# Performance work log

Measured on AMD Instinct MI355X. Metric: run time of the kernel, lower is better.

## Reference

```python
import math
import jax, jax.numpy as jnp
from jax import lax

D_MODEL = 2048
BATCH = 2
SEQ = 16384
DEPTH = 1

CHUNK = 64
N_PREV_CHUNKS = 8
BAND = (N_PREV_CHUNKS + 1) * CHUNK
ATTN_HEADS = 8
ATTN_HEAD_DIM = 128
ATTN_WIDTH = ATTN_HEADS * ATTN_HEAD_DIM
REL_CLIP = 128
SSM_WIDTH = D_MODEL // 2
SSM_GROUP = 16
SSM_GROUPS = SSM_WIDTH // SSM_GROUP
SSM_STATE = 64
DT_MIN = 0.001
DT_MAX = 0.1
IN_SPLITS = (ATTN_WIDTH, 2 * ATTN_WIDTH, 3 * ATTN_WIDTH, 3 * ATTN_WIDTH + SSM_WIDTH,
             3 * ATTN_WIDTH + SSM_WIDTH + D_MODEL)
IN_WIDTH = 3 * ATTN_WIDTH + SSM_WIDTH + 2 * D_MODEL
PEER_HEADS = 8
PEER_NKEYS = 128
PEER_EXPERTS = PEER_NKEYS * PEER_NKEYS
PEER_HALF = 128
PEER_QDIM = 2 * PEER_HALF
PEER_TOPK = 16
PEER_BLOCK = 128
PLE_DIM = 256
LN_EPS = 1e-5


def layer_norm(x, g, b):
    xf = x.astype(jnp.float32)
    mu = jnp.mean(xf, axis=-1, keepdims=True)
    var = jnp.mean(jnp.square(xf - mu), axis=-1, keepdims=True)
    y = (xf - mu) * lax.rsqrt(var + LN_EPS)
    return (y * g + b).astype(x.dtype)


def rms_norm(x, g):
    xf = x.astype(jnp.float32)
    y = xf * lax.rsqrt(jnp.mean(jnp.square(xf), axis=-1, keepdims=True) + LN_EPS)
    return (y * g).astype(x.dtype)


def chunk_attention(q, k, v, rel_bias):
    b, s, h, dh = q.shape
    nc = s // CHUNK
    pad = N_PREV_CHUNKS * CHUNK
    kp = jnp.pad(k, ((0, 0), (pad, 0), (0, 0), (0, 0)))
    vp = jnp.pad(v, ((0, 0), (pad, 0), (0, 0), (0, 0)))
    q_pos = jnp.arange(CHUNK)
    k_pos = jnp.arange(BAND)
    rel = (pad + q_pos)[:, None] - k_pos[None, :]
    rel_idx = jnp.clip(rel, -REL_CLIP, REL_CLIP) + REL_CLIP
    bias = rel_bias[:, rel_idx].astype(jnp.float32)
    scale = dh ** -0.5
    qc = q.reshape(b, nc, CHUNK, h, dh).transpose(1, 0, 2, 3, 4)

    def one_chunk(args):
        c, qb = args
        start = c * CHUNK
        kb = lax.dynamic_slice_in_dim(kp, start, BAND, axis=1)
        vb = lax.dynamic_slice_in_dim(vp, start, BAND, axis=1)
        sc = jnp.einsum('bqhd,bkhd->bhqk', qb, kb).astype(jnp.float32) * scale + bias
        valid = (start - pad + k_pos) >= 0
        sc = jnp.where(valid, sc, -1e30)
        w = jax.nn.softmax(sc, axis=-1).astype(vb.dtype)
        return jnp.einsum('bhqk,bkhd->bqhd', w, vb)

    out = lax.map(one_chunk, (jnp.arange(nc), qc))
    return out.transpose(1, 0, 2, 3, 4).reshape(b, s, h * dh)


def _complex_affine_combine(e1, e2):
    a1r, a1i, b1r, b1i = e1
    a2r, a2i, b2r, b2i = e2
    ar = a1r * a2r - a1i * a2i
    ai = a1r * a2i + a1i * a2r
    br = a2r * b1r - a2i * b1i + b2r
    bi = a2r * b1i + a2i * b1r + b2i
    return (ar, ai, br, bi)


def s5_scan(u, lam_re, lam_im, log_dt, b_re, b_im, c_re, c_im, d_skip):
    s = u.shape[1]
    lr = lam_re.astype(jnp.float32)
    li = lam_im.astype(jnp.float32)
    dt = jnp.exp(log_dt.astype(jnp.float32))[:, None]
    mag = jnp.exp(lr * dt)
    ab_re = mag * jnp.cos(li * dt)
    ab_im = mag * jnp.sin(li * dt)
    nr = ab_re - 1.0
    ni = ab_im
    den = lr * lr + li * li
    f_re = (nr * lr + ni * li) / den
    f_im = (ni * lr - nr * li) / den
    br = b_re.astype(jnp.float32)
    bi = b_im.astype(jnp.float32)
    bb_re = f_re[..., None] * br - f_im[..., None] * bi
    bb_im = f_re[..., None] * bi + f_im[..., None] * br
    uf = u.astype(jnp.float32)
    bu_re = jnp.einsum('bsgh,gph->bsgp', uf, bb_re)
    bu_im = jnp.einsum('bsgh,gph->bsgp', uf, bb_im)
    g, p_dim = ab_re.shape
    a_re = jnp.broadcast_to(ab_re, (1, s, g, p_dim))
    a_im = jnp.broadcast_to(ab_im, (1, s, g, p_dim))
    _, _, h_re, h_im = lax.associative_scan(
        _complex_affine_combine, (a_re, a_im, bu_re, bu_im), axis=1)
    y = (jnp.einsum('ghp,bsgp->bsgh', c_re.astype(jnp.float32), h_re)
         - jnp.einsum('ghp,bsgp->bsgh', c_im.astype(jnp.float32), h_im)
         + d_skip.astype(jnp.float32) * uf)
    return y.astype(u.dtype)


def mixer(h, w_in, rel_bias, lam_re, lam_im, log_dt, b_re, b_im, c_re, c_im, d_skip,
          w_ssm_glu, w_attn_up, w_ssm_up, w_out):
    b, s, _ = h.shape
    z = h @ w_in
    q, k, v, u, g_attn, g_ssm = jnp.split(z, IN_SPLITS, axis=-1)
    hd = (b, s, ATTN_HEADS, ATTN_HEAD_DIM)
    y_attn = chunk_attention(q.reshape(hd), k.reshape(hd), v.reshape(hd), rel_bias)
    y_ssm = s5_scan(u.reshape(b, s, SSM_GROUPS, SSM_GROUP), lam_re, lam_im, log_dt,
                    b_re, b_im, c_re, c_im, d_skip).reshape(b, s, SSM_WIDTH)
    y_ssm = jax.nn.gelu(y_ssm)
    y_ssm = y_ssm * jax.nn.sigmoid(y_ssm @ w_ssm_glu)
    merged = (jax.nn.sigmoid(g_attn) * (y_attn @ w_attn_up)
              + jax.nn.sigmoid(g_ssm) * (y_ssm @ w_ssm_up))
    return merged @ w_out


def peer_ffn(h, w_q, sub_keys, u_table, v_table):
    b, s, d = h.shape
    q = (h @ w_q).reshape(b, s, PEER_HEADS, 2, PEER_HALF)
    sc = jnp.einsum('bsrch,rckh->bsrck', q, sub_keys).astype(jnp.float32)
    v_half, i_half = lax.top_k(sc, PEER_TOPK)
    cand = v_half[..., 0, :, None] + v_half[..., 1, None, :]
    cand_idx = i_half[..., 0, :, None] * PEER_NKEYS + i_half[..., 1, None, :]
    cand = cand.reshape(b, s, PEER_HEADS, PEER_TOPK * PEER_TOPK)
    cand_idx = cand_idx.reshape(b, s, PEER_HEADS, PEER_TOPK * PEER_TOPK)
    top_sc, pos = lax.top_k(cand, PEER_TOPK)
    experts = jnp.take_along_axis(cand_idx, pos, axis=-1)
    gates = jax.nn.softmax(top_sc, axis=-1)
    nb = s // PEER_BLOCK
    hb = h.reshape(b, nb, PEER_BLOCK, d).transpose(1, 0, 2, 3)
    eb = experts.reshape(b, nb, PEER_BLOCK, PEER_HEADS, PEER_TOPK).transpose(1, 0, 2, 3, 4)
    gb = gates.reshape(b, nb, PEER_BLOCK, PEER_HEADS, PEER_TOPK).transpose(1, 0, 2, 3, 4)

    def apply_block(args):
        hk, ek, gk = args
        u = u_table[ek]
        act = jax.nn.gelu(jnp.einsum('btd,btrkd->btrk', hk, u).astype(jnp.float32))
        w = (gk * act).astype(hk.dtype)
        return jnp.einsum('btrk,btrkd->btd', w, v_table[ek])

    y = lax.map(apply_block, (hb, eb, gb))
    return y.transpose(1, 0, 2, 3).reshape(b, s, d)


def setup_inputs(seed: int = 0) -> dict:
    key = jax.random.key(seed)
    ks = jax.random.split(key, 32)
    f32 = jnp.float32
    beta = (8.0 * DEPTH) ** -0.25
    nrm = lambda k, shape, sc: jax.random.normal(k, shape, f32) * sc
    L = DEPTH
    lam_im0 = jnp.broadcast_to(math.pi * jnp.arange(SSM_STATE, dtype=f32), (L, SSM_GROUPS, SSM_STATE))
    return {
        "x": nrm(ks[0], (BATCH, SEQ, D_MODEL), 1.0),
        "p": nrm(ks[1], (DEPTH, BATCH, SEQ, PLE_DIM), 1.0),
        "ln_in_g": 1.0 + nrm(ks[2], (D_MODEL,), 0.02),
        "ln_in_b": nrm(ks[3], (D_MODEL,), 0.02),
        "w_in": nrm(ks[4], (L, D_MODEL, IN_WIDTH), D_MODEL ** -0.5),
        "attn_rel_bias": nrm(ks[5], (L, ATTN_HEADS, 2 * REL_CLIP + 1), 0.1),
        "ssm_lam_re": -0.5 + nrm(ks[6], (L, SSM_GROUPS, SSM_STATE), 0.01),
        "ssm_lam_im": lam_im0 + nrm(ks[7], (L, SSM_GROUPS, SSM_STATE), 0.01),
        "ssm_log_dt": jax.random.uniform(ks[8], (L, SSM_GROUPS), f32,
                                         math.log(DT_MIN), math.log(DT_MAX)),
        "ssm_b_re": nrm(ks[9], (L, SSM_GROUPS, SSM_STATE, SSM_GROUP), (2 * SSM_GROUP) ** -0.5),
        "ssm_b_im": nrm(ks[10], (L, SSM_GROUPS, SSM_STATE, SSM_GROUP), (2 * SSM_GROUP) ** -0.5),
        "ssm_c_re": nrm(ks[11], (L, SSM_GROUPS, SSM_GROUP, SSM_STATE), SSM_STATE ** -0.5),
        "ssm_c_im": nrm(ks[12], (L, SSM_GROUPS, SSM_GROUP, SSM_STATE), SSM_STATE ** -0.5),
        "ssm_d": nrm(ks[13], (L, SSM_GROUPS, SSM_GROUP), 1.0),
        "w_ssm_glu": nrm(ks[14], (L, SSM_WIDTH, SSM_WIDTH), SSM_WIDTH ** -0.5),
        "w_attn_up": nrm(ks[15], (L, ATTN_WIDTH, D_MODEL), ATTN_WIDTH ** -0.5),
        "w_ssm_up": nrm(ks[16], (L, SSM_WIDTH, D_MODEL), SSM_WIDTH ** -0.5),
        "w_mix_out": nrm(ks[17], (L, D_MODEL, D_MODEL), beta * D_MODEL ** -0.5),
        "ln1_g": 1.0 + nrm(ks[18], (L, D_MODEL), 0.02),
        "ln1_b": nrm(ks[19], (L, D_MODEL), 0.02),
        "w_peer_q": nrm(ks[20], (L, D_MODEL, PEER_HEADS * PEER_QDIM), D_MODEL ** -0.5),
        "peer_sub_keys": nrm(ks[21], (L, PEER_HEADS, 2, PEER_NKEYS, PEER_HALF), PEER_HALF ** -0.5),
        "peer_u": nrm(ks[22], (L, PEER_EXPERTS, D_MODEL), D_MODEL ** -0.5),
        "peer_v": nrm(ks[23], (L, PEER_EXPERTS, D_MODEL), beta * PEER_HEADS ** -0.5),
        "ple_w_in": nrm(ks[24], (L, PLE_DIM, D_MODEL), PLE_DIM ** -0.5),
        "ple_norm_g": 1.0 + nrm(ks[25], (L, D_MODEL), 0.02),
        "ple_w_gate": nrm(ks[26], (L, D_MODEL, D_MODEL), D_MODEL ** -0.5),
        "ln2_g": 1.0 + nrm(ks[27], (L, D_MODEL), 0.02),
        "ln2_b": nrm(ks[28], (L, D_MODEL), 0.02),
    }


def reference(x, p, ln_in_g, ln_in_b, w_in, attn_rel_bias, ssm_lam_re, ssm_lam_im, ssm_log_dt,
              ssm_b_re, ssm_b_im, ssm_c_re, ssm_c_im, ssm_d, w_ssm_glu, w_attn_up, w_ssm_up,
              w_mix_out, ln1_g, ln1_b, w_peer_q, peer_sub_keys, peer_u, peer_v, ple_w_in,
              ple_norm_g, ple_w_gate, ln2_g, ln2_b):
    alpha = (2.0 * DEPTH) ** 0.25
    h = layer_norm(x, ln_in_g, ln_in_b)
    for i in range(DEPTH):
        mix = mixer(h, w_in[i], attn_rel_bias[i], ssm_lam_re[i], ssm_lam_im[i], ssm_log_dt[i],
                    ssm_b_re[i], ssm_b_im[i], ssm_c_re[i], ssm_c_im[i], ssm_d[i],
                    w_ssm_glu[i], w_attn_up[i], w_ssm_up[i], w_mix_out[i])
        h = layer_norm(alpha * h + mix, ln1_g[i], ln1_b[i])
        ple = rms_norm(p[i] @ ple_w_in[i], ple_norm_g[i]) * jax.nn.sigmoid(h @ ple_w_gate[i])
        ffn = peer_ffn(h, w_peer_q[i], peer_sub_keys[i], peer_u[i], peer_v[i])
        h = layer_norm(alpha * h + ffn + ple, ln2_g[i], ln2_b[i])
    return h
```

## Files before the change

kernel.hip:

```cpp
#include <hip/hip_runtime.h>
#include <hip/hip_bf16.h>
#include <hip/hip_cooperative_groups.h>
#include <cstdio>
namespace cg = cooperative_groups;

#ifndef MULTI
#define MULTI 0
#endif

typedef unsigned short u16;
using bf16x8 = __attribute__((ext_vector_type(8))) short;
using f32x4 = __attribute__((ext_vector_type(4))) float;

constexpr int T_ = 32768;
constexpr int S_ = 16384;
constexpr int D_ = 2048;
constexpr int SSM_L = 128;
constexpr int SSM_NC = S_ / SSM_L;
constexpr float ALPHA = 1.189207115002721f;
constexpr size_t MB = 1024ull * 1024ull;

constexpr size_t O_WIN = 0 * MB, O_WGLU = 32 * MB, O_WAU = 34 * MB, O_WSU = 38 * MB, O_WOUT = 42 * MB,
                 O_WPQ = 50 * MB, O_WPG = 58 * MB, O_WPIN = 66 * MB, O_SK = 67 * MB, O_BCAT = 67 * MB + 512 * 1024,
                 O_CCAT = 68 * MB, O_LAM = 68 * MB + 256 * 1024, O_UB = 70 * MB, O_VB = 134 * MB, O_SBUF = 198 * MB,
                 O_H = 206 * MB, O_Q = 334 * MB, O_K = 398 * MB, O_VT = 462 * MB, O_U2 = 526 * MB, O_G = 590 * MB,
                 O_YA = 846 * MB, O_YS = 910 * MB, O_PB = 974 * MB;
constexpr size_t O_YG = O_VT, O_MERGED = O_Q, O_PRE1 = O_G, O_PQ = O_Q, O_SG = O_VT, O_E = O_G,
                 O_HV = O_G + 128 * MB, O_HI = O_G + 160 * MB, O_EXP = O_G + 192 * MB, O_GATE = O_G + 208 * MB;

struct Params {
  const float *x, *p, *ln_in_g, *ln_in_b, *w_in, *rel_bias, *lam_re, *lam_im, *log_dt, *b_re, *b_im, *c_re, *c_im,
      *ssm_d, *w_glu, *w_au, *w_su, *w_out, *ln1_g, *ln1_b, *w_pq, *sub_keys, *peer_u, *peer_v, *ple_w_in, *ple_g,
      *ple_w_gate, *ln2_g, *ln2_b;
  float* out;
  char* ws;
};

__device__ __forceinline__ int tidx() { int t = threadIdx.x; asm volatile("" : "+v"(t)); return t; }
__device__ __forceinline__ u16 f2bf(float f) {
  unsigned u = __float_as_uint(f);
  u += 0x7fffu + ((u >> 16) & 1u);
  return (u16)(u >> 16);
}
__device__ __forceinline__ float bf2f(u16 h) { return __uint_as_float(((unsigned)h) << 16); }
typedef __bf16 hwbf16x2 __attribute__((ext_vector_type(2)));
typedef float hwf32x2 __attribute__((ext_vector_type(2)));
__device__ __forceinline__ unsigned pack2(float a, float b) {
  hwf32x2 v = {a, b};
  hwbf16x2 r = __builtin_convertvector(v, hwbf16x2);
  return *(unsigned*)&r;
}
__device__ __forceinline__ float lo2f(unsigned u) { return __uint_as_float(u << 16); }
__device__ __forceinline__ float hi2f(unsigned u) { return __uint_as_float(u & 0xffff0000u); }
__device__ __forceinline__ float sigmoidf_(float x) { return __builtin_amdgcn_rcpf(1.f + __expf(-x)); }
__device__ __forceinline__ float gelu_tanh(float x) {
  float u = 0.7978845608028654f * (x + 0.044715f * x * x * x);
  float t = 1.f - 2.f * __builtin_amdgcn_rcpf(1.f + __expf(2.f * u));
  return 0.5f * x * (1.f + t);
}
__device__ __forceinline__ float wave_sum(float v) {
#pragma unroll
  for (int o = 32; o >= 1; o >>= 1) v += __shfl_xor(v, o);
  return v;
}
__device__ __forceinline__ void store_bf4(u16* dst, float a, float b, float c, float d) {
  uint2 v; v.x = pack2(a, b); v.y = pack2(c, d);
  *(uint2*)dst = v;
}

__device__ __forceinline__ void gemm_kloop(f32x4 (&acc)[4][4], const u16* __restrict__ A, int lda,
                                           const u16* __restrict__ Bt, int ldb, int K, u16* lds) {
// ... 61 lines not shown
  for (int i = 0; i < 2; ++i)
    __builtin_amdgcn_global_load_lds((const unsigned*)(gb + (size_t)(64 * i) * ldb), (unsigned*)(lw + 8192 + i * 2048), 16, 0, 0);
  __syncthreads();
  const int co = (lq ^ ((0x78 >> (2 * ((lr >> 2) & 3))) & 3)) * 8;
  for (int kt = 0; kt < nk; ++kt) {
    if (kt + 1 < nk) {
      u16* lw2 = lw + ((kt + 1) & 1) * 12288;
#pragma unroll
      for (int i = 0; i < 4; ++i)
        __builtin_amdgcn_global_load_lds((const unsigned*)(ga + (size_t)(64 * i) * lda + (kt + 1) * 32), (unsigned*)(lw2 + i * 2048), 16, 0, 0);
#pragma unroll
      for (int i = 0; i < 2; ++i)
        __builtin_amdgcn_global_load_lds((const unsigned*)(gb + (size_t)(64 * i) * ldb + (kt + 1) * 32), (unsigned*)(lw2 + 8192 + i * 2048), 16, 0, 0);
    }
    const u16* sa = lds + (kt & 1) * 12288;
    const u16* sb = sa + 8192;
    bf16x8 af[4];
#pragma unroll
    for (int mi = 0; mi < 4; ++mi) af[mi] = *(const bf16x8*)(sa + (wid * 64 + mi * 16 + lr) * 32 + co);
#pragma unroll
    for (int nh = 0; nh < 2; ++nh) {
      bf16x8 bfr[4];
#pragma unroll
      for (int ni = 0; ni < 4; ++ni) bfr[ni] = *(const bf16x8*)(sb + ((nh * 4 + ni) * 16 + lr) * 32 + co);
#pragma unroll
      for (int mi = 0; mi < 4; ++mi)
#pragma unroll
        for (int ni = 0; ni < 4; ++ni)
          acc[mi][nh * 4 + ni] = __builtin_amdgcn_mfma_f32_16x16x32_bf16(bfr[ni], af[mi], acc[mi][nh * 4 + ni], 0, 0, 0);
    }
    __syncthreads();
  }
}

#define ZERO_ACC8(acc)                                  \
  _Pragma("unroll") for (int _a = 0; _a < 4; ++_a)      \
  _Pragma("unroll") for (int _b = 0; _b < 8; ++_b) acc[_a][_b] = f32x4{0.f, 0.f, 0.f, 0.f};

#define FOR_TILES_XCD(t, ntiles) \
  for (int _k = 0, t = (bid & 7) * (nb >> 3) + (bid >> 3); t < (ntiles); ++_k, t = ((_k * 8 + (bid & 7)) * (nb >> 3)) + (bid >> 3))

#define EPI_COORDS                                                             \
  const int lane = tidx() & 63, wid = tidx() >> 6, wm = wid >> 1, wn = wid & 1; \
  const int lr = lane & 15, lq = lane >> 4;

__device__ void tconv_tile(const float* __restrict__ W, int K, int N, u16* __restrict__ Wt, int tile, float* lds) {
  const int tid = tidx();
  const int ntn = N >> 6;
  const int kt = tile / ntn, nt = tile % ntn;
  const int c4 = (tid & 15) * 4;
#pragma unroll
  for (int i = 0; i < 4; ++i) {
    int r = (tid >> 4) + 16 * i;
    float4 v = *(const float4*)(W + (size_t)(kt * 64 + r) * N + nt * 64 + c4);
    lds[r * 65 + c4 + 0] = v.x; lds[r * 65 + c4 + 1] = v.y; lds[r * 65 + c4 + 2] = v.z; lds[r * 65 + c4 + 3] = v.w;
  }
  __syncthreads();
  const int n = tid >> 2, kseg = (tid & 3) * 16;
  unsigned o[8];
#pragma unroll
  for (int j = 0; j < 8; ++j) o[j] = pack2(lds[(kseg + 2 * j) * 65 + n], lds[(kseg + 2 * j + 1) * 65 + n]);
  u16* dst = Wt + (size_t)(nt * 64 + n) * K + kt * 64 + kseg;
  *(uint4*)dst = uint4{o[0], o[1], o[2], o[3]};
  *(uint4*)(dst + 8) = uint4{o[4], o[5], o[6], o[7]};
  __syncthreads();
}
// ... 106 lines not shown
  lam[1 * 4096 + i] = (float)ai;
  lam[2 * 4096 + i] = (float)pr;
  lam[3 * 4096 + i] = (float)pi;
}

__device__ void phase0(const Params& P, int bid, int nb, u16* lds) {
  const size_t gtid = (size_t)bid * 256 + tidx(), nth = (size_t)nb * 256;
#define TCONV(wp, KK, NN, OFF) \
  for (int t = bid; t < ((KK) >> 6) * ((NN) >> 6); t += nb) tconv_tile(wp, KK, NN, (u16*)(P.ws + OFF), t, (float*)lds);
  TCONV(P.w_in, 2048, 8192, O_WIN)
  TCONV(P.w_glu, 1024, 1024, O_WGLU)
  TCONV(P.w_au, 1024, 2048, O_WAU)
  TCONV(P.w_su, 1024, 2048, O_WSU)
  TCONV(P.w_out, 2048, 2048, O_WOUT)
  TCONV(P.w_pq, 2048, 2048, O_WPQ)
  TCONV(P.ple_w_gate, 2048, 2048, O_WPG)
  TCONV(P.ple_w_in, 256, 2048, O_WPIN)
  conv_fp8_rows(P.peer_u, (unsigned char*)(P.ws + O_U8), (float*)(P.ws + O_RSU), bid * 4 + (tidx() >> 6), nb * 4);
  conv_fp8_rows(P.peer_v, (unsigned char*)(P.ws + O_V8), (float*)(P.ws + O_RSV), bid * 4 + (tidx() >> 6), nb * 4);
  conv_linear(P.sub_keys, (u16*)(P.ws + O_SK), (size_t)16 * 128 * 128 / 8, gtid, nth);
  conv_linear(P.p, (u16*)(P.ws + O_PB), (size_t)T_ * 256 / 8, gtid, nth);
  for (size_t i = gtid; i < 4096; i += nth) ssm_consts(P, (int)i);
  ln_rows(P.x, P.ln_in_g, P.ln_in_b, (u16*)(P.ws + O_H), bid * 4 + (tidx() >> 6), nb * 4);
}

__device__ void phase1(const Params& P, int bid, int nb, u16* lds) {
  const u16* H = (const u16*)(P.ws + O_H);
  const u16* W = (const u16*)(P.ws + O_WIN);
  u16* Q = (u16*)(P.ws + O_Q);
  u16* Kb = (u16*)(P.ws + O_K);
  u16* Vt = (u16*)(P.ws + O_VT);
  u16* U2 = (u16*)(P.ws + O_U2);
  u16* G = (u16*)(P.ws + O_G);
  EPI_COORDS
  const int ntiles = 128 * 64;
  for (int t = bid, rnd = 0; t < ntiles; t += nb, ++rnd) {
    const int mt = t >> 6, nt = (t & 7) + 8 * ((((t >> 3) & 7) + rnd) & 7);
    f32x4 acc[4][8];
    ZERO_ACC8(acc)
    gemm_kloop2(acc, H + (size_t)mt * 256 * D_, D_, W + (size_t)nt * 128 * D_, D_, D_, lds);
    const int region = nt >> 3;
#pragma unroll
    for (int mi = 0; mi < 4; ++mi) {
      const int m = mt * 256 + wid * 64 + mi * 16 + lr;
#pragma unroll
      for (int ni = 0; ni < 8; ++ni) {
        const int n = nt * 128 + ni * 16 + lq * 4;
        f32x4 a = acc[mi][ni];
        if (region == 0) {
          const float sc = 0.08838834764831845f;
          store_bf4(Q + (size_t)m * 1024 + n, a[0] * sc, a[1] * sc, a[2] * sc, a[3] * sc);
        } else if (region == 1) {
          store_bf4(Kb + (size_t)m * 1024 + (n - 1024), a[0], a[1], a[2], a[3]);
        } else if (region == 2) {
          const int b = m >> 14, tt = m & (S_ - 1);
#pragma unroll
          for (int j = 0; j < 4; ++j) Vt[((size_t)(b * 1024 + (n - 2048 + j))) * S_ + tt] = f2bf(a[j]);
        } else if (region == 3) {
          store_bf4(U2 + (size_t)m * 1024 + (n - 3072), a[0], a[1], a[2], a[3]);
        } else {
          store_bf4(G + (size_t)m * 4096 + (n - 4096), sigmoidf_(a[0]), sigmoidf_(a[1]), sigmoidf_(a[2]), sigmoidf_(a[3]));
        }
      }
    }
  }
}

__device__ void attn_item(const Params& P, int item, u16* lds) {
  const int c = item & 255, hd = (item >> 8) & 7, b = item >> 11;
  const int tid = tidx(), lane = tid & 63, w = tid >> 6, lr = lane & 15, lq = lane >> 4;
  u16* Ks = lds;
  u16* Vs = lds + 64 * 136;
  float* bs = (float*)(lds + 64 * 136 + 128 * 72);
  const u16* Q = (const u16*)(P.ws + O_Q);
  const u16* Kb = (const u16*)(P.ws + O_K);
  const u16* Vt = (const u16*)(P.ws + O_VT);
  u16* ya = (u16*)(P.ws + O_YA);
  __syncthreads();
  for (int i = tid; i < 257; i += 256) bs[i] = P.rel_bias[hd * 257 + i];
  bf16x8 qf[4];
  {
    const u16* qp = Q + (size_t)(b * S_ + c * 64 + w * 16 + lr) * 1024 + hd * 128 + lq * 8;
#pragma unroll
    for (int ks = 0; ks < 4; ++ks) qf[ks] = *(const bf16x8*)(qp + ks * 32);
  }
  f32x4 oacc[8];
#pragma unroll
  for (int d = 0; d < 8; ++d) oacc[d] = f32x4{0.f, 0.f, 0.f, 0.f};
  float m_run = -1e30f, lsum = 0.f;
  const int i0 = (c < 8) ? (8 - c) : 0;
  const int qi = w * 16 + lr;
#define KV_ADDR_K(r, kc_) (Kb + (size_t)(b * S_ + (kc_) * 64 + ((tid + 256 * (r)) >> 4)) * 1024 + hd * 128 + ((tid + 256 * (r)) & 15) * 8)
#define KV_ADDR_V(r, kc_) (Vt + ((size_t)(b * 1024 + hd * 128 + ((tid + 256 * (r)) >> 3))) * S_ + (kc_) * 64 + ((tid + 256 * (r)) & 7) * 8)
#define KV_LOAD(kc_)                                                                   \
  kr0 = *(const uint4*)KV_ADDR_K(0, kc_); kr1 = *(const uint4*)KV_ADDR_K(1, kc_);     \
  kr2 = *(const uint4*)KV_ADDR_K(2, kc_); kr3 = *(const uint4*)KV_ADDR_K(3, kc_);     \
  vr0 = *(const uint4*)KV_ADDR_V(0, kc_); vr1 = *(const uint4*)KV_ADDR_V(1, kc_);     \
  vr2 = *(const uint4*)KV_ADDR_V(2, kc_); vr3 = *(const uint4*)KV_ADDR_V(3, kc_);
#define KS_W(r) (Ks + ((tid + 256 * (r)) >> 4) * 136 + ((tid + 256 * (r)) & 15) * 8)
#define VS_W(r) (Vs + ((tid + 256 * (r)) >> 3) * 72 + ((tid + 256 * (r)) & 7) * 8)
  uint4 kr0, kr1, kr2, kr3, vr0, vr1, vr2, vr3;
  KV_LOAD(c - 8 + i0)
  for (int i = i0; i <= 8; ++i) {
    __syncthreads();
    *(uint4*)KS_W(0) = kr0; *(uint4*)KS_W(1) = kr1; *(uint4*)KS_W(2) = kr2; *(uint4*)KS_W(3) = kr3;
    *(uint4*)VS_W(0) = vr0; *(uint4*)VS_W(1) = vr1; *(uint4*)VS_W(2) = vr2; *(uint4*)VS_W(3) = vr3;
    __syncthreads();
    if (i < 8) { KV_LOAD(c - 8 + i + 1) }
    f32x4 sacc[4];
#pragma unroll
    for (int kt = 0; kt < 4; ++kt) {
      sacc[kt] = f32x4{0.f, 0.f, 0.f, 0.f};
#pragma unroll
      for (int ks = 0; ks < 4; ++ks) {
        bf16x8 kf = *(const bf16x8*)(Ks + (kt * 16 + lr) * 136 + ks * 32 + lq * 8);
        sacc[kt] = __builtin_amdgcn_mfma_f32_16x16x32_bf16(kf, qf[ks], sacc[kt], 0, 0, 0);
      }
    }
    float tmax = -1e30f;
#pragma unroll
    for (int kt = 0; kt < 4; ++kt)
#pragma unroll
      for (int j = 0; j < 4; ++j) {
        int kb = i * 64 + kt * 16 + lq * 4 + j;
        int rel = 512 + qi - kb;
        rel = min(max(rel, -128), 128) + 128;
        float s = sacc[kt][j] + bs[rel];
        sacc[kt][j] = s;
        tmax = fmaxf(tmax, s);
      }
    tmax = fmaxf(tmax, __shfl_xor(tmax, 16));
    tmax = fmaxf(tmax, __shfl_xor(tmax, 32));
    const float m_new = fmaxf(m_run, tmax);
    const float corr = __expf(m_run - m_new);
    m_run = m_new;
    float ps = 0.f;
#pragma unroll
    for (int kt = 0; kt < 4; ++kt)
#pragma unroll
      for (int j = 0; j < 4; ++j) {
        float pv = __expf(sacc[kt][j] - m_new);
        sacc[kt][j] = pv;
        ps += pv;
      }
    lsum = lsum * corr + ps;
#pragma unroll
    for (int d = 0; d < 8; ++d) {
      oacc[d][0] *= corr; oacc[d][1] *= corr; oacc[d][2] *= corr; oacc[d][3] *= corr;
    }
#pragma unroll
    for (int kk = 0; kk < 2; ++kk) {
      union { bf16x8 v; unsigned u[4]; } pf;
      pf.u[0] = pack2(sacc[2 * kk][0], sacc[2 * kk][1]);
      pf.u[1] = pack2(sacc[2 * kk][2], sacc[2 * kk][3]);
      pf.u[2] = pack2(sacc[2 * kk + 1][0], sacc[2 * kk + 1][1]);
      pf.u[3] = pack2(sacc[2 * kk + 1][2], sacc[2 * kk + 1][3]);
#pragma unroll
      for (int d = 0; d < 8; ++d) {
        union { bf16x8 v; uint2 h[2]; } vf;
        vf.h[0] = *(const uint2*)(Vs + (d * 16 + lr) * 72 + kk * 32 + lq * 4);
        vf.h[1] = *(const uint2*)(Vs + (d * 16 + lr) * 72 + kk * 32 + 16 + lq * 4);
        oacc[d] = __builtin_amdgcn_mfma_f32_16x16x32_bf16(vf.v, pf.v, oacc[d], 0, 0, 0);
      }
    }
  }
  lsum += __shfl_xor(lsum, 16);
  lsum += __shfl_xor(lsum, 32);
  const float inv = 1.f / lsum;
  u16* op = ya + (size_t)(b * S_ + c * 64 + w * 16 + lr) * 1024 + hd * 128 + lq * 4;
#pragma unroll
  for (int d = 0; d < 8; ++d) store_bf4(op + d * 16, oacc[d][0] * inv, oacc[d][1] * inv, oacc[d][2] * inv, oacc[d][3] * inv);
}

template <int PASS>
__device__ void ssm_item(const Params& P, int item, char* ldsw) {
  const int sc = item & 15, seq = item >> 4, g = seq & 63, b = seq >> 6;
  const int lane = tidx() & 63, lr = lane & 15, lq = lane >> 4;
  float* BuS = (float*)ldsw;
  u16* Hs = (u16*)(ldsw + 8192);
  const u16* bcat = (const u16*)(P.ws + O_BCAT);
  const u16* ccat = (const u16*)(P.ws + O_CCAT);
  const float* lam = (const float*)(P.ws + O_LAM);
  const u16* U2 = (const u16*)(P.ws + O_U2);
  float* Sbuf = (float*)(P.ws + O_SBUF);
  u16* ys = (u16*)(P.ws + O_YS);
  const float ar = lam[g * 64 + lane], ai = lam[4096 + g * 64 + lane];
  bf16x8 bfrag[8];
#pragma unroll
  for (int nt = 0; nt < 8; ++nt) bfrag[nt] = *(const bf16x8*)(bcat + (g * 128 + nt * 16 + lr) * 32 + lq * 8);
  float sr = 0.f, si = 0.f;
  bf16x8 cfrag[4];
  float dsk[4];
  if (PASS == 2) {
#pragma unroll
    for (int ks = 0; ks < 4; ++ks) cfrag[ks] = *(const bf16x8*)(ccat + (g * 16 + lr) * 128 + ks * 32 + lq * 8);
#pragma unroll
    for (int j = 0; j < 4; ++j) dsk[j] = P.ssm_d[g * 16 + lq * 4 + j];
// ... 54 lines not shown
      float y2 = gelu_tanh(yacc[2] + dsk[2] * lo2f(uu.y));
      float y3 = gelu_tanh(yacc[3] + dsk[3] * hi2f(uu.y));
      store_bf4(ys + (tok0 + lr) * 1024 + g * 16 + lq * 4, y0, y1, y2, y3);
      asm volatile("s_waitcnt lgkmcnt(0)" ::: "memory");
    }
  }
  }
  if (PASS == 1) {
    Sbuf[((size_t)seq * 16 + sc) * 128 + lane] = sr;
    Sbuf[((size_t)seq * 16 + sc) * 128 + 64 + lane] = si;
  }
}

__device__ void phase2(const Params& P, int bid, int nb, u16* lds) {
  for (int it = bid; it < 4096 + 512; it += nb) {
    if (it < 4096) {
      attn_item(P, it, lds);
    } else {
      __syncthreads();
      const int w = tidx() >> 6;
      ssm_item<1>(P, (it - 4096) * 4 + w, (char*)lds + w * 12544);
    }
  }
}
__device__ void phase3(const Params& P, int bid, int nb, u16* lds) {
  const int w = tidx() >> 6;
  for (int it = bid; it < 512; it += nb) ssm_item<2>(P, it * 4 + w, (char*)lds + w * 12544);
}

__device__ void phase4(const Params& P, int bid, int nb, u16* lds) {
  const u16* ys = (const u16*)(P.ws + O_YS);
  const u16* W = (const u16*)(P.ws + O_WGLU);
  u16* yg = (u16*)(P.ws + O_YG);
  EPI_COORDS
  FOR_TILES_XCD(t, 128 * 8) {
    const int mt = t >> 3, nt = t & 7;
    f32x4 acc[4][8];
    ZERO_ACC8(acc)
    gemm_kloop2(acc, ys + (size_t)mt * 256 * 1024, 1024, W + (size_t)nt * 128 * 1024, 1024, 1024, lds);
#pragma unroll
    for (int mi = 0; mi < 4; ++mi) {
      const int m = mt * 256 + wid * 64 + mi * 16 + lr;
#pragma unroll
      for (int ni = 0; ni < 8; ++ni) {
        const int n = nt * 128 + ni * 16 + lq * 4;
        uint2 yy = *(const uint2*)(ys + (size_t)m * 1024 + n);
        f32x4 a = acc[mi][ni];
        store_bf4(yg + (size_t)m * 1024 + n, lo2f(yy.x) * sigmoidf_(a[0]), hi2f(yy.x) * sigmoidf_(a[1]),
                  lo2f(yy.y) * sigmoidf_(a[2]), hi2f(yy.y) * sigmoidf_(a[3]));
      }
    }
  }
}

__device__ void phase5(const Params& P, int bid, int nb, u16* lds) {
  const u16* ya = (const u16*)(P.ws + O_YA);
  const u16* yg = (const u16*)(P.ws + O_YG);
  const u16* Wa = (const u16*)(P.ws + O_WAU);
  const u16* Wsu = (const u16*)(P.ws + O_WSU);
  const u16* G = (const u16*)(P.ws + O_G);
  u16* mg = (u16*)(P.ws + O_MERGED);
  EPI_COORDS
  FOR_TILES_XCD(t, 128 * 16) {
    const int mt = t >> 4, nt = t & 15;
#pragma unroll 1
    for (int part = 0; part < 2; ++part) {
      f32x4 acc[4][8];
      ZERO_ACC8(acc)
      gemm_kloop2(acc, (part ? yg : ya) + (size_t)mt * 256 * 1024, 1024, (part ? Wsu : Wa) + (size_t)nt * 128 * 1024, 1024,
                  1024, lds);
      const u16* Gp = G + part * 2048;
#pragma unroll
      for (int mi = 0; mi < 4; ++mi) {
        const int m = mt * 256 + wid * 64 + mi * 16 + lr;
#pragma unroll
        for (int ni = 0; ni < 8; ++ni) {
          const int n = nt * 128 + ni * 16 + lq * 4;
          const uint2 gg = *(const uint2*)(Gp + (size_t)m * 4096 + n);
          f32x4 a = acc[mi][ni];
          float o0 = a[0] * lo2f(gg.x), o1 = a[1] * hi2f(gg.x), o2 = a[2] * lo2f(gg.y), o3 = a[3] * hi2f(gg.y);
          if (part) {
            const uint2 pv = *(const uint2*)(mg + (size_t)m * D_ + n);
            o0 += lo2f(pv.x); o1 += hi2f(pv.x); o2 += lo2f(pv.y); o3 += hi2f(pv.y);
          }
          store_bf4(mg + (size_t)m * D_ + n, o0, o1, o2, o3);
        }
      }
    }
  }
}

__device__ void phase6(const Params& P, int bid, int nb, u16* lds) {
  const u16* mg = (const u16*)(P.ws + O_MERGED);
  const u16* W = (const u16*)(P.ws + O_WOUT);
  const u16* H = (const u16*)(P.ws + O_H);
  float* pre1 = (float*)(P.ws + O_PRE1);
  EPI_COORDS
  FOR_TILES_XCD(t, 128 * 16) {
    const int mt = t >> 4, nt = t & 15;
    f32x4 acc[4][8];
    ZERO_ACC8(acc)
    gemm_kloop2(acc, mg + (size_t)mt * 256 * D_, D_, W + (size_t)nt * 128 * D_, D_, D_, lds);
#pragma unroll
    for (int mi = 0; mi < 4; ++mi) {
      const int m = mt * 256 + wid * 64 + mi * 16 + lr;
#pragma unroll
      for (int ni = 0; ni < 8; ++ni) {
        const int n = nt * 128 + ni * 16 + lq * 4;
        uint2 hh = *(const uint2*)(H + (size_t)m * D_ + n);
        f32x4 a = acc[mi][ni];
        float4 o;
        o.x = ALPHA * lo2f(hh.x) + a[0]; o.y = ALPHA * hi2f(hh.x) + a[1];
        o.z = ALPHA * lo2f(hh.y) + a[2]; o.w = ALPHA * hi2f(hh.y) + a[3];
        *(float4*)(pre1 + (size_t)m * D_ + n) = o;
      }
    }
  }
}

__device__ void phase8(const Params& P, int bid, int nb, u16* lds) {
  const u16* H = (const u16*)(P.ws + O_H);
  const u16* Pb = (const u16*)(P.ws + O_PB);
  u16* PQ = (u16*)(P.ws + O_PQ);
  u16* SG = (u16*)(P.ws + O_SG);
  u16* E = (u16*)(P.ws + O_E);
  EPI_COORDS
  FOR_TILES_XCD(t, 3 * 2048) {
    const int which = t >> 11, tt = t & 2047, mt = tt >> 4, nt = tt & 15;
    f32x4 acc[4][8];
    ZERO_ACC8(acc)
    u16* dst;
    if (which == 0) {
      gemm_kloop2(acc, H + (size_t)mt * 256 * D_, D_, (const u16*)(P.ws + O_WPQ) + (size_t)nt * 128 * D_, D_, D_, lds);
      dst = PQ;
    } else if (which == 1) {
      gemm_kloop2(acc, H + (size_t)mt * 256 * D_, D_, (const u16*)(P.ws + O_WPG) + (size_t)nt * 128 * D_, D_, D_, lds);
      dst = SG;
    } else {
      gemm_kloop2(acc, Pb + (size_t)mt * 256 * 256, 256, (const u16*)(P.ws + O_WPIN) + (size_t)nt * 128 * 256, 256, 256, lds);
      dst = E;
    }
#pragma unroll
    for (int mi = 0; mi < 4; ++mi) {
      const int m = mt * 256 + wid * 64 + mi * 16 + lr;
#pragma unroll
      for (int ni = 0; ni < 8; ++ni) {
        const int n = nt * 128 + ni * 16 + lq * 4;
        f32x4 a = acc[mi][ni];
        if (which == 1) { a[0] = sigmoidf_(a[0]); a[1] = sigmoidf_(a[1]); a[2] = sigmoidf_(a[2]); a[3] = sigmoidf_(a[3]); }
        store_bf4(dst + (size_t)m * D_ + n, a[0], a[1], a[2], a[3]);
      }
    }
  }
}

struct Top16 { float v[16]; int i[16]; };
__device__ __forceinline__ void top_init(Top16& t) {
#pragma unroll
  for (int k = 0; k < 16; ++k) { t.v[k] = -INFINITY; t.i[k] = 0; }
}
__device__ __forceinline__ void top_insert(Top16& t, float x, int id) {
  const bool c = x > t.v[15];
  t.v[15] = c ? x : t.v[15];
  t.i[15] = c ? id : t.i[15];
#pragma unroll
  for (int k = 15; k >= 1; --k) {
    const bool s = t.v[k] > t.v[k - 1];
    const float a = t.v[k - 1], b = t.v[k];
    const int ia = t.i[k - 1], ib = t.i[k];
    t.v[k - 1] = s ? b : a; t.v[k] = s ? a : b;
    t.i[k - 1] = s ? ib : ia; t.i[k] = s ? ia : ib;
  }
}

__device__ void phase9(const Params& P, int bid, int nb, u16* lds) {
  const u16* PQ = (const u16*)(P.ws + O_PQ);
  const u16* SK = (const u16*)(P.ws + O_SK);
  float* HV = (float*)(P.ws + O_HV);
  int* HI = (int*)(P.ws + O_HI);
  float* Sc = (float*)lds;
// ... 257 lines not shown
#pragma unroll
        for (int j = 0; j < 4; ++j) {
          const int k = q * 16 + j4 * 4 + j;
          float v = ALPHA * hf[k] + y[k] + ef[k] * rr * gq[j] * sg[k];
          y[k] = v;
          s1 += v;
        }
      }
    const float mu = wave_sum(s1) * (1.f / D_);
    float s2 = 0.f;
#pragma unroll
    for (int k = 0; k < 32; ++k) { float d = y[k] - mu; s2 += d * d; }
    const float rstd = rsqrtf(wave_sum(s2) * (1.f / D_) + 1e-5f);
#pragma unroll
    for (int q = 0; q < 2; ++q)
#pragma unroll
      for (int j4 = 0; j4 < 4; ++j4) {
        const int col = q * 1024 + lane * 16 + j4 * 4;
        const int k = q * 16 + j4 * 4;
        float4 g = *(const float4*)(P.ln2_g + col), b = *(const float4*)(P.ln2_b + col);
        float4 o;
        o.x = (y[k + 0] - mu) * rstd * g.x + b.x; o.y = (y[k + 1] - mu) * rstd * g.y + b.y;
        o.z = (y[k + 2] - mu) * rstd * g.z + b.z; o.w = (y[k + 3] - mu) * rstd * g.w + b.w;
        *(float4*)(P.out + (size_t)tok * D_ + col) = o;
      }
  }
}

constexpr size_t O_BAR = 1000 * MB;
__device__ __forceinline__ void gbar(unsigned* ctr, unsigned& epoch, unsigned nb) {
  epoch += nb;
  asm volatile("s_waitcnt vmcnt(0)" ::: "memory");
  __syncthreads();
  if (tidx() == 0) {
    __builtin_amdgcn_fence(__ATOMIC_RELEASE, "agent");
    asm volatile("s_waitcnt vmcnt(0)" ::: "memory");
    __hip_atomic_fetch_add(ctr, 1u, __ATOMIC_RELAXED, __HIP_MEMORY_SCOPE_AGENT);
    while (__hip_atomic_load(ctr, __ATOMIC_RELAXED, __HIP_MEMORY_SCOPE_AGENT) < epoch) __builtin_amdgcn_s_sleep(2);
    __builtin_amdgcn_fence(__ATOMIC_ACQUIRE, "agent");
    asm volatile("s_waitcnt vmcnt(0)" ::: "memory");
  }
  __syncthreads();
}

__device__ __forceinline__ void run_phase(const Params& P, int ph, int bid, int nb, u16* lds) {
  switch (ph) {
    case 0: phase0(P, bid, nb, lds); break;
    case 1: phase1(P, bid, nb, lds); break;
    case 2: phase2(P, bid, nb, lds); break;
    case 3: phase3(P, bid, nb, lds); break;
    case 4: phase4(P, bid, nb, lds); break;
    case 5: phase5(P, bid, nb, lds); break;
    case 6: phase6(P, bid, nb, lds); break;
    case 7: ln_rows((const float*)(P.ws + O_PRE1), P.ln1_g, P.ln1_b, (u16*)(P.ws + O_H), bid * 4 + (tidx() >> 6), nb * 4); break;
    case 8: phase8(P, bid, nb, lds); break;
    case 9: phase9(P, bid, nb, lds); break;
    case 10: phase10(P, bid, nb, lds); break;
    case 11: phase11(P, bid, nb); break;
  }
}
constexpr int NPHASE = 12;

#if MULTI
__global__ void __launch_bounds__(256, 2) phase_kernel(Params P, int ph) {
  __shared__ __attribute__((aligned(16))) u16 lds[36864];
  run_phase(P, ph, blockIdx.x, gridDim.x, lds);
}
#else
__global__ void __launch_bounds__(256, 2) mega_kernel(Params P) {
  __shared__ __attribute__((aligned(16))) u16 lds[36864];
  cg::grid_group grid = cg::this_grid();
  const int bid = blockIdx.x, nb = gridDim.x;
  unsigned* ctr = (unsigned*)(P.ws + O_BAR);
  unsigned ep = 0;
  phase0(P, bid, nb, lds); grid.sync();
  phase1(P, bid, nb, lds); gbar(ctr, ep, nb);
  phase2(P, bid, nb, lds); gbar(ctr, ep, nb);
  phase3(P, bid, nb, lds); gbar(ctr, ep, nb);
  phase4(P, bid, nb, lds); gbar(ctr, ep, nb);
  phase5(P, bid, nb, lds); gbar(ctr, ep, nb);
  phase6(P, bid, nb, lds); gbar(ctr, ep, nb);
  ln_rows((const float*)(P.ws + O_PRE1), P.ln1_g, P.ln1_b, (u16*)(P.ws + O_H), bid * 4 + (tidx() >> 6), nb * 4);
  gbar(ctr, ep, nb);
  phase8(P, bid, nb, lds); gbar(ctr, ep, nb);
  phase9(P, bid, nb, lds); gbar(ctr, ep, nb);
  phase10(P, bid, nb, lds); gbar(ctr, ep, nb);
  phase11(P, bid, nb);
}
#endif

extern "C" void kernel_launch(void* const* d_in, const int* in_sizes, int n_in, void* d_out, int out_size, void* d_ws,
                              size_t ws_size, hipStream_t stream) {
  Params p{};
  const float** pp = (const float**)&p;
  for (int i = 0; i < 29; ++i) pp[i] = (const float*)d_in[i];
  p.out = (float*)d_out;
  p.ws = (char*)d_ws;
  if (ws_size < 1001 * MB) fprintf(stderr, "workspace too small: %zu\n", ws_size);
#if MULTI
  for (int ph = 0; ph < NPHASE; ++ph) phase_kernel<<<512, 256, 0, stream>>>(p, ph);
#else
  static int grid_blocks = 0;
  if (!grid_blocks) {
    int dev = 0, cus = 0, per_cu = 0;
    hipGetDevice(&dev);
    hipDeviceGetAttribute(&cus, hipDeviceAttributeMultiprocessorCount, dev);
    hipOccupancyMaxActiveBlocksPerMultiprocessor(&per_cu, mega_kernel, 256, 0);
    if (per_cu > 2) per_cu = 2;
    grid_blocks = cus * per_cu;
  }
  (void)hipMemsetAsync((char*)d_ws + O_BAR, 0, 256, stream);
  void* args[] = {&p};
  hipError_t e = hipLaunchCooperativeKernel((void*)mega_kernel, dim3(grid_blocks), dim3(256), args, 0, stream);
  if (e != hipSuccess) fprintf(stderr, "cooperative launch failed: %s (grid %d)\n", hipGetErrorString(e), grid_blocks);
#endif
}
```

Measured before the change: 6.696 ms.

## Use 512-thread blocks with 256x256 GEMM tiles and double-buffered attention KV loads

After: 6.017 ms. 10.2% less time.

```diff
diff --git a/kernel.hip b/kernel.hip
--- a/kernel.hip
+++ b/kernel.hip
@@ -36,7 +36,8 @@
   char* ws;
 };
 
-__device__ __forceinline__ int tidx() { int t = threadIdx.x; asm volatile("" : "+v"(t)); return t; }
+__device__ __forceinline__ int tidx() { int t = threadIdx.x & 255; asm volatile("" : "+v"(t)); return t; }
+__device__ __forceinline__ int rtid() { int t = threadIdx.x; asm volatile("" : "+v"(t)); return t; }
 __device__ __forceinline__ u16 f2bf(float f) {
   unsigned u = __float_as_uint(f);
   u += 0x7fffu + ((u >> 16) & 1u);
@@ -164,6 +165,59 @@
     __syncthreads();
   }
 }
+
+__device__ __forceinline__ void gemm_kloop3(f32x4 (&acc)[4][8], const u16* __restrict__ A, int lda,
+                                            const u16* __restrict__ Bt, int ldb, int K, u16* lds) {
+  const int tid = rtid(), lane = tid & 63, wid = tid >> 6, wm = wid >> 1, wn = wid & 1;
+  const int lr = lane & 15, lq = lane >> 4;
+  const int nk = K >> 6;
+  const int srow = tid >> 3, sc = (tid & 7) ^ (srow & 7);
+  const u16* ga = A + (size_t)srow * lda + sc * 8;
+  const u16* gb = Bt + (size_t)srow * ldb + sc * 8;
+  u16* lw = lds + tid * 8;
+#pragma unroll
+  for (int i = 0; i < 4; ++i) {
+    __builtin_amdgcn_global_load_lds((const unsigned*)(ga + (size_t)(64 * i) * lda), (unsigned*)(lw + i * 4096), 16, 0, 0);
+    __builtin_amdgcn_global_load_lds((const unsigned*)(gb + (size_t)(64 * i) * ldb), (unsigned*)(lw + 16384 + i * 4096), 16, 0, 0);
+  }
+  __syncthreads();
+  const int swz = lr & 7;
+  for (int kt = 0; kt < nk; ++kt) {
+    if (kt + 1 < nk) {
+      u16* lw2 = lw + ((kt + 1) & 1) * 32768;
+#pragma unroll
+      for (int i = 0; i < 4; ++i) {
+        __builtin_amdgcn_global_load_lds((const unsigned*)(ga + (size_t)(64 * i) * lda + (kt + 1) * 64), (unsigned*)(lw2 + i * 4096), 16, 0, 0);
+        __builtin_amdgcn_global_load_lds((const unsigned*)(gb + (size_t)(64 * i) * ldb + (kt + 1) * 64), (unsigned*)(lw2 + 16384 + i * 4096), 16, 0, 0);
+      }
+    }
+    const u16* sa = lds + (kt & 1) * 32768;
+    const u16* sb = sa + 16384;
+#pragma unroll
+    for (int ks = 0; ks < 2; ++ks) {
+      const int co = ((ks * 4 + lq) ^ swz) * 8;
+      bf16x8 af[4];
+#pragma unroll
+      for (int mi = 0; mi < 4; ++mi) af[mi] = *(const bf16x8*)(sa + (wm * 64 + mi * 16 + lr) * 64 + co);
+#pragma unroll
+      for (int nh = 0; nh < 2; ++nh) {
+        bf16x8 bfr[4];
+#pragma unroll
+        for (int ni = 0; ni < 4; ++ni) bfr[ni] = *(const bf16x8*)(sb + (wn * 128 + (nh * 4 + ni) * 16 + lr) * 64 + co);
+#pragma unroll
+        for (int mi = 0; mi < 4; ++mi)
+#pragma unroll
+          for (int ni = 0; ni < 4; ++ni)
+            acc[mi][nh * 4 + ni] = __builtin_amdgcn_mfma_f32_16x16x32_bf16(bfr[ni], af[mi], acc[mi][nh * 4 + ni], 0, 0, 0);
+      }
+    }
+    __syncthreads();
+  }
+}
+
+#define EPI_COORDS3                                                             \
+  const int lane = rtid() & 63, wid = rtid() >> 6, wm = wid >> 1, wn = wid & 1; \
+  const int lr = lane & 15, lq = lane >> 4;
 
 #define ZERO_ACC8(acc)                                  \
   _Pragma("unroll") for (int _a = 0; _a < 4; ++_a)      \
@@ -336,20 +390,20 @@
   u16* Vt = (u16*)(P.ws + O_VT);
   u16* U2 = (u16*)(P.ws + O_U2);
   u16* G = (u16*)(P.ws + O_G);
-  EPI_COORDS
-  const int ntiles = 128 * 64;
-  for (int t = bid, rnd = 0; t < ntiles; t += nb, ++rnd) {
-    const int mt = t >> 6, nt = (t & 7) + 8 * ((((t >> 3) & 7) + rnd) & 7);
+  EPI_COORDS3
+  const int ntiles = 128 * 32;
+  for (int t = bid; t < ntiles; t += nb) {
+    const int mt = t >> 5, nt = t & 31;
     f32x4 acc[4][8];
     ZERO_ACC8(acc)
-    gemm_kloop2(acc, H + (size_t)mt * 256 * D_, D_, W + (size_t)nt * 128 * D_, D_, D_, lds);
-    const int region = nt >> 3;
+    gemm_kloop3(acc, H + (size_t)mt * 256 * D_, D_, W + (size_t)nt * 256 * D_, D_, D_, lds);
+    const int region = (nt * 256 + wn * 128) >> 10;
 #pragma unroll
     for (int mi = 0; mi < 4; ++mi) {
-      const int m = mt * 256 + wid * 64 + mi * 16 + lr;
+      const int m = mt * 256 + wm * 64 + mi * 16 + lr;
 #pragma unroll
       for (int ni = 0; ni < 8; ++ni) {
-        const int n = nt * 128 + ni * 16 + lq * 4;
+        const int n = nt * 256 + wn * 128 + ni * 16 + lq * 4;
         f32x4 a = acc[mi][ni];
         if (region == 0) {
           const float sc = 0.08838834764831845f;
@@ -371,7 +425,7 @@
 }
 
 __device__ void attn_item(const Params& P, int item, u16* lds) {
-  const int c = item & 255, hd = (item >> 8) & 7, b = item >> 11;
+  const int c = item >> 4, hd = item & 7, b = (item >> 3) & 1;
   const int tid = tidx(), lane = tid & 63, w = tid >> 6, lr = lane & 15, lq = lane >> 4;
   u16* Ks = lds;
   u16* Vs = lds + 64 * 136;
@@ -403,14 +457,16 @@
   vr2 = *(const uint4*)KV_ADDR_V(2, kc_); vr3 = *(const uint4*)KV_ADDR_V(3, kc_);
 #define KS_W(r) (Ks + ((tid + 256 * (r)) >> 4) * 136 + ((tid + 256 * (r)) & 15) * 8)
 #define VS_W(r) (Vs + ((tid + 256 * (r)) >> 3) * 72 + ((tid + 256 * (r)) & 7) * 8)
-  uint4 kr0, kr1, kr2, kr3, vr0, vr1, vr2, vr3;
-  KV_LOAD(c - 8 + i0)
-  for (int i = i0; i <= 8; ++i) {
-    __syncthreads();
-    *(uint4*)KS_W(0) = kr0; *(uint4*)KS_W(1) = kr1; *(uint4*)KS_W(2) = kr2; *(uint4*)KS_W(3) = kr3;
-    *(uint4*)VS_W(0) = vr0; *(uint4*)VS_W(1) = vr1; *(uint4*)VS_W(2) = vr2; *(uint4*)VS_W(3) = vr3;
-    __syncthreads();
-    if (i < 8) { KV_LOAD(c - 8 + i + 1) }
+#define KV_LOADS(S, kc_)                                                                \
+  S##k0 = *(const uint4*)KV_ADDR_K(0, kc_); S##k1 = *(const uint4*)KV_ADDR_K(1, kc_);   \
+  S##k2 = *(const uint4*)KV_ADDR_K(2, kc_); S##k3 = *(const uint4*)KV_ADDR_K(3, kc_);   \
+  S##v0 = *(const uint4*)KV_ADDR_V(0, kc_); S##v1 = *(const uint4*)KV_ADDR_V(1, kc_);   \
+  S##v2 = *(const uint4*)KV_ADDR_V(2, kc_); S##v3 = *(const uint4*)KV_ADDR_V(3, kc_);
+#define KV_WRITES(S)                                                                                   \
+  *(uint4*)KS_W(0) = S##k0; *(uint4*)KS_W(1) = S##k1; *(uint4*)KS_W(2) = S##k2; *(uint4*)KS_W(3) = S##k3; \
+  *(uint4*)VS_W(0) = S##v0; *(uint4*)VS_W(1) = S##v1; *(uint4*)VS_W(2) = S##v2; *(uint4*)VS_W(3) = S##v3;
+  uint4 Ak0, Ak1, Ak2, Ak3, Av0, Av1, Av2, Av3, Bk0, Bk1, Bk2, Bk3, Bv0, Bv1, Bv2, Bv3;
+  auto tile_compute = [&](const int i) {
     f32x4 sacc[4];
 #pragma unroll
     for (int kt = 0; kt < 4; ++kt) {
@@ -467,6 +523,21 @@
         oacc[d] = __builtin_amdgcn_mfma_f32_16x16x32_bf16(vf.v, pf.v, oacc[d], 0, 0, 0);
       }
     }
+  };
+  KV_LOADS(A, c - 8 + i0)
+  if (i0 + 1 <= 8) { KV_LOADS(B, c - 8 + i0 + 1) }
+  for (int i = i0; i <= 8; i += 2) {
+    __syncthreads();
+    KV_WRITES(A)
+    __syncthreads();
+    if (i + 2 <= 8) { KV_LOADS(A, c - 8 + i + 2) }
+    tile_compute(i);
+    if (i + 1 > 8) break;
+    __syncthreads();
+    KV_WRITES(B)
+    __syncthreads();
+    if (i + 3 <= 8) { KV_LOADS(B, c - 8 + i + 3) }
+    tile_compute(i + 1);
   }
   lsum += __shfl_xor(lsum, 16);
   lsum += __shfl_xor(lsum, 32);
@@ -587,18 +658,18 @@
   const u16* ys = (const u16*)(P.ws + O_YS);
   const u16* W = (const u16*)(P.ws + O_WGLU);
   u16* yg = (u16*)(P.ws + O_YG);
-  EPI_COORDS
-  FOR_TILES_XCD(t, 128 * 8) {
-    const int mt = t >> 3, nt = t & 7;
+  EPI_COORDS3
+  FOR_TILES_XCD(t, 128 * 4) {
+    const int mt = t >> 2, nt = t & 3;
     f32x4 acc[4][8];
     ZERO_ACC8(acc)
-    gemm_kloop2(acc, ys + (size_t)mt * 256 * 1024, 1024, W + (size_t)nt * 128 * 1024, 1024, 1024, lds);
+    gemm_kloop3(acc, ys + (size_t)mt * 256 * 1024, 1024, W + (size_t)nt * 256 * 1024, 1024, 1024, lds);
 #pragma unroll
     for (int mi = 0; mi < 4; ++mi) {
-      const int m = mt * 256 + wid * 64 + mi * 16 + lr;
+      const int m = mt * 256 + wm * 64 + mi * 16 + lr;
 #pragma unroll
       for (int ni = 0; ni < 8; ++ni) {
-        const int n = nt * 128 + ni * 16 + lq * 4;
+        const int n = nt * 256 + wn * 128 + ni * 16 + lq * 4;
         uint2 yy = *(const uint2*)(ys + (size_t)m * 1024 + n);
         f32x4 a = acc[mi][ni];
         store_bf4(yg + (size_t)m * 1024 + n, lo2f(yy.x) * sigmoidf_(a[0]), hi2f(yy.x) * sigmoidf_(a[1]),
@@ -615,22 +686,22 @@
   const u16* Wsu = (const u16*)(P.ws + O_WSU);
   const u16* G = (const u16*)(P.ws + O_G);
   u16* mg = (u16*)(P.ws + O_MERGED);
-  EPI_COORDS
-  FOR_TILES_XCD(t, 128 * 16) {
-    const int mt = t >> 4, nt = t & 15;
+  EPI_COORDS3
+  FOR_TILES_XCD(t, 128 * 8) {
+    const int mt = t >> 3, nt = t & 7;
 #pragma unroll 1
     for (int part = 0; part < 2; ++part) {
       f32x4 acc[4][8];
       ZERO_ACC8(acc)
-      gemm_kloop2(acc, (part ? yg : ya) + (size_t)mt * 256 * 1024, 1024, (part ? Wsu : Wa) + (size_t)nt * 128 * 1024, 1024,
+      gemm_kloop3(acc, (part ? yg : ya) + (size_t)mt * 256 * 1024, 1024, (part ? Wsu : Wa) + (size_t)nt * 256 * 1024, 1024,
                   1024, lds);
       const u16* Gp = G + part * 2048;
 #pragma unroll
       for (int mi = 0; mi < 4; ++mi) {
-        const int m = mt * 256 + wid * 64 + mi * 16 + lr;
+        const int m = mt * 256 + wm * 64 + mi * 16 + lr;
 #pragma unroll
         for (int ni = 0; ni < 8; ++ni) {
-          const int n = nt * 128 + ni * 16 + lq * 4;
+          const int n = nt * 256 + wn * 128 + ni * 16 + lq * 4;
           const uint2 gg = *(const uint2*)(Gp + (size_t)m * 4096 + n);
           f32x4 a = acc[mi][ni];
           float o0 = a[0] * lo2f(gg.x), o1 = a[1] * hi2f(gg.x), o2 = a[2] * lo2f(gg.y), o3 = a[3] * hi2f(gg.y);
@@ -650,18 +721,18 @@
   const u16* W = (const u16*)(P.ws + O_WOUT);
   const u16* H = (const u16*)(P.ws + O_H);
   float* pre1 = (float*)(P.ws + O_PRE1);
-  EPI_COORDS
-  FOR_TILES_XCD(t, 128 * 16) {
-    const int mt = t >> 4, nt = t & 15;
+  EPI_COORDS3
+  FOR_TILES_XCD(t, 128 * 8) {
+    const int mt = t >> 3, nt = t & 7;
     f32x4 acc[4][8];
     ZERO_ACC8(acc)
-    gemm_kloop2(acc, mg + (size_t)mt * 256 * D_, D_, W + (size_t)nt * 128 * D_, D_, D_, lds);
+    gemm_kloop3(acc, mg + (size_t)mt * 256 * D_, D_, W + (size_t)nt * 256 * D_, D_, D_, lds);
 #pragma unroll
     for (int mi = 0; mi < 4; ++mi) {
-      const int m = mt * 256 + wid * 64 + mi * 16 + lr;
+      const int m = mt * 256 + wm * 64 + mi * 16 + lr;
 #pragma unroll
       for (int ni = 0; ni < 8; ++ni) {
-        const int n = nt * 128 + ni * 16 + lq * 4;
+        const int n = nt * 256 + wn * 128 + ni * 16 + lq * 4;
         uint2 hh = *(const uint2*)(H + (size_t)m * D_ + n);
         f32x4 a = acc[mi][ni];
         float4 o;
@@ -679,28 +750,28 @@
   u16* PQ = (u16*)(P.ws + O_PQ);
   u16* SG = (u16*)(P.ws + O_SG);
   u16* E = (u16*)(P.ws + O_E);
-  EPI_COORDS
-  FOR_TILES_XCD(t, 3 * 2048) {
-    const int which = t >> 11, tt = t & 2047, mt = tt >> 4, nt = tt & 15;
+  EPI_COORDS3
+  FOR_TILES_XCD(t, 3 * 1024) {
+    const int which = t >> 10, tt = t & 1023, mt = tt >> 3, nt = tt & 7;
     f32x4 acc[4][8];
     ZERO_ACC8(acc)
     u16* dst;
     if (which == 0) {
-      gemm_kloop2(acc, H + (size_t)mt * 256 * D_, D_, (const u16*)(P.ws + O_WPQ) + (size_t)nt * 128 * D_, D_, D_, lds);
+      gemm_kloop3(acc, H + (size_t)mt * 256 * D_, D_, (const u16*)(P.ws + O_WPQ) + (size_t)nt * 256 * D_, D_, D_, lds);
       dst = PQ;
     } else if (which == 1) {
-      gemm_kloop2(acc, H + (size_t)mt * 256 * D_, D_, (const u16*)(P.ws + O_WPG) + (size_t)nt * 128 * D_, D_, D_, lds);
+      gemm_kloop3(acc, H + (size_t)mt * 256 * D_, D_, (const u16*)(P.ws + O_WPG) + (size_t)nt * 256 * D_, D_, D_, lds);
       dst = SG;
     } else {
-      gemm_kloop2(acc, Pb + (size_t)mt * 256 * 256, 256, (const u16*)(P.ws + O_WPIN) + (size_t)nt * 128 * 256, 256, 256, lds);
+      gemm_kloop3(acc, Pb + (size_t)mt * 256 * 256, 256, (const u16*)(P.ws + O_WPIN) + (size_t)nt * 256 * 256, 256, 256, lds);
       dst = E;
     }
 #pragma unroll
     for (int mi = 0; mi < 4; ++mi) {
-      const int m = mt * 256 + wid * 64 + mi * 16 + lr;
+      const int m = mt * 256 + wm * 64 + mi * 16 + lr;
 #pragma unroll
       for (int ni = 0; ni < 8; ++ni) {
-        const int n = nt * 128 + ni * 16 + lq * 4;
+        const int n = nt * 256 + wn * 128 + ni * 16 + lq * 4;
         f32x4 a = acc[mi][ni];
         if (which == 1) { a[0] = sigmoidf_(a[0]); a[1] = sigmoidf_(a[1]); a[2] = sigmoidf_(a[2]); a[3] = sigmoidf_(a[3]); }
         store_bf4(dst + (size_t)m * D_ + n, a[0], a[1], a[2], a[3]);
@@ -1024,7 +1095,7 @@
   epoch += nb;
   asm volatile("s_waitcnt vmcnt(0)" ::: "memory");
   __syncthreads();
-  if (tidx() == 0) {
+  if (threadIdx.x == 0) {
     __builtin_amdgcn_fence(__ATOMIC_RELEASE, "agent");
     asm volatile("s_waitcnt vmcnt(0)" ::: "memory");
     __hip_atomic_fetch_add(ctr, 1u, __ATOMIC_RELAXED, __HIP_MEMORY_SCOPE_AGENT);
@@ -1035,51 +1106,31 @@
   __syncthreads();
 }
 
-__device__ __forceinline__ void run_phase(const Params& P, int ph, int bid, int nb, u16* lds) {
-  switch (ph) {
-    case 0: phase0(P, bid, nb, lds); break;
-    case 1: phase1(P, bid, nb, lds); break;
-    case 2: phase2(P, bid, nb, lds); break;
-    case 3: phase3(P, bid, nb, lds); break;
-    case 4: phase4(P, bid, nb, lds); break;
-    case 5: phase5(P, bid, nb, lds); break;
-    case 6: phase6(P, bid, nb, lds); break;
-    case 7: ln_rows((const float*)(P.ws + O_PRE1), P.ln1_g, P.ln1_b, (u16*)(P.ws + O_H), bid * 4 + (tidx() >> 6), nb * 4); break;
-    case 8: phase8(P, bid, nb, lds); break;
-    case 9: phase9(P, bid, nb, lds); break;
-    case 10: phase10(P, bid, nb, lds); break;
-    case 11: phase11(P, bid, nb); break;
-  }
-}
 constexpr int NPHASE = 12;
 
-#if MULTI
-__global__ void __launch_bounds__(256, 2) phase_kernel(Params P, int ph) {
-  __shared__ __attribute__((aligned(16))) u16 lds[36864];
-  run_phase(P, ph, blockIdx.x, gridDim.x, lds);
-}
-#else
-__global__ void __launch_bounds__(256, 2) mega_kernel(Params P) {
-  __shared__ __attribute__((aligned(16))) u16 lds[36864];
+__global__ void __launch_bounds__(512, 2) mega_kernel(Params P) {
+  extern __shared__ __attribute__((aligned(16))) u16 dlds[];
   cg::grid_group grid = cg::this_grid();
-  const int bid = blockIdx.x, nb = gridDim.x;
+  const int rb = blockIdx.x, rnb = gridDim.x;
+  const int half = threadIdx.x >> 8;
+  const int bid = rb * 2 + half, nb = rnb * 2;
+  u16* lds = dlds + half * 36864;
   unsigned* ctr = (unsigned*)(P.ws + O_BAR);
   unsigned ep = 0;
   phase0(P, bid, nb, lds); grid.sync();
-  phase1(P, bid, nb, lds); gbar(ctr, ep, nb);
-  phase2(P, bid, nb, lds); gbar(ctr, ep, nb);
-  phase3(P, bid, nb, lds); gbar(ctr, ep, nb);
-  phase4(P, bid, nb, lds); gbar(ctr, ep, nb);
-  phase5(P, bid, nb, lds); gbar(ctr, ep, nb);
-  phase6(P, bid, nb, lds); gbar(ctr, ep, nb);
+  phase1(P, rb, rnb, dlds); gbar(ctr, ep, rnb);
+  phase2(P, bid, nb, lds); gbar(ctr, ep, rnb);
+  phase3(P, bid, nb, lds); gbar(ctr, ep, rnb);
+  phase4(P, rb, rnb, dlds); gbar(ctr, ep, rnb);
+  phase5(P, rb, rnb, dlds); gbar(ctr, ep, rnb);
+  phase6(P, rb, rnb, dlds); gbar(ctr, ep, rnb);
   ln_rows((const float*)(P.ws + O_PRE1), P.ln1_g, P.ln1_b, (u16*)(P.ws + O_H), bid * 4 + (tidx() >> 6), nb * 4);
-  gbar(ctr, ep, nb);
-  phase8(P, bid, nb, lds); gbar(ctr, ep, nb);
-  phase9(P, bid, nb, lds); gbar(ctr, ep, nb);
-  phase10(P, bid, nb, lds); gbar(ctr, ep, nb);
+  gbar(ctr, ep, rnb);
+  phase8(P, rb, rnb, dlds); gbar(ctr, ep, rnb);
+  phase9(P, bid, nb, lds); gbar(ctr, ep, rnb);
+  phase10(P, bid, nb, lds); gbar(ctr, ep, rnb);
   phase11(P, bid, nb);
 }
-#endif
 
 extern "C" void kernel_launch(void* const* d_in, const int* in_sizes, int n_in, void* d_out, int out_size, void* d_ws,
                               size_t ws_size, hipStream_t stream) {
@@ -1089,21 +1140,19 @@
   p.out = (float*)d_out;
   p.ws = (char*)d_ws;
   if (ws_size < 1001 * MB) fprintf(stderr, "workspace too small: %zu\n", ws_size);
-#if MULTI
-  for (int ph = 0; ph < NPHASE; ++ph) phase_kernel<<<512, 256, 0, stream>>>(p, ph);
-#else
+  constexpr size_t kDynLds = 147456;
   static int grid_blocks = 0;
   if (!grid_blocks) {
     int dev = 0, cus = 0, per_cu = 0;
-    hipGetDevice(&dev);
-    hipDeviceGetAttribute(&cus, hipDeviceAttributeMultiprocessorCount, dev);
-    hipOccupancyMaxActiveBlocksPerMultiprocessor(&per_cu, mega_kernel, 256, 0);
-    if (per_cu > 2) per_cu = 2;
+    (void)hipGetDevice(&dev);
+    (void)hipDeviceGetAttribute(&cus, hipDeviceAttributeMultiprocessorCount, dev);
+    (void)hipFuncSetAttribute((const void*)mega_kernel, hipFuncAttributeMaxDynamicSharedMemorySize, (int)kDynLds);
+    (void)hipOccupancyMaxActiveBlocksPerMultiprocessor(&per_cu, mega_kernel, 512, kDynLds);
+    if (per_cu > 1) per_cu = 1;
     grid_blocks = cus * per_cu;
   }
   (void)hipMemsetAsync((char*)d_ws + O_BAR, 0, 256, stream);
   void* args[] = {&p};
-  hipError_t e = hipLaunchCooperativeKernel((void*)mega_kernel, dim3(grid_blocks), dim3(256), args, 0, stream);
+  hipError_t e = hipLaunchCooperativeKernel((void*)mega_kernel, dim3(grid_blocks), dim3(512), args, kDynLds, stream);
   if (e != hipSuccess) fprintf(stderr, "cooperative launch failed: %s (grid %d)\n", hipGetErrorString(e), grid_blocks);
-#endif
-}
+}
```
